# Kernel optimization log

Hardware: AMD Instinct MI355X
Metric: run time of the kernel (lower is better)

Reference implementation:

```python
import math, functools
import jax, jax.numpy as jnp
from jax import lax
import numpy as np

D_MODEL = 1024
BATCH = 4
SEQ = 4096
DEPTH = 4
DEC_BATCH = 8
DEC_SEQ = 64
PAST_LEN = 1024

CHUNK = 64
Q_BLOCK = 128
HEAD_DIM = 64
D_RWKV = D_MODEL // 2
N_RWKV_HEADS = D_RWKV // HEAD_DIM
LORA_DECAY = 64
LORA_ICLR = 64
N_DIFF_HEADS = D_MODEL // (4 * HEAD_DIM)
D_DIFF = N_DIFF_HEADS * 2 * HEAD_DIM
PLE_DIM = 256
NORM_EPS = 1e-6
GN_EPS = 64e-5
SUBLN_EPS = 1e-5
NEG_INF = -1e30
SHIFT_COLS = 3 * D_RWKV + LORA_DECAY + LORA_ICLR
RWKV_SIZES = (D_RWKV, D_RWKV, D_RWKV, LORA_DECAY, LORA_ICLR)
IN_SIZES = (SHIFT_COLS, D_RWKV, D_DIFF, D_DIFF, D_DIFF, D_DIFF, D_MODEL, D_MODEL)
IN_COLS = SHIFT_COLS + D_RWKV + 4 * D_DIFF + 2 * D_MODEL


def _split_points(sizes):
    return [int(s) for s in np.cumsum(sizes)[:-1]]


def rms_norm(x, g, eps=NORM_EPS):
    xf = x.astype(jnp.float32)
    y = xf * lax.rsqrt(jnp.mean(xf * xf, axis=-1, keepdims=True) + eps)
    return (y * g.astype(jnp.float32)).astype(x.dtype)


def head_group_norm(o, g, b):
    mu = jnp.mean(o, axis=-1, keepdims=True)
    var = jnp.mean(jnp.square(o - mu), axis=-1, keepdims=True)
    hn = o.shape[-2:]
    y = (o - mu) * lax.rsqrt(var + GN_EPS)
    y = y * g.astype(jnp.float32).reshape(hn) + b.astype(jnp.float32).reshape(hn)
    return y.reshape(o.shape[:-2] + (hn[0] * hn[1],))


def alibi_slopes():
    return jnp.asarray([2.0 ** (-8.0 * (h + 1) / N_DIFF_HEADS) for h in range(N_DIFF_HEADS)], dtype=jnp.float32)


def diff_attend(q, k, v, q_pos, k_pos, lam):
    s = jnp.einsum('bqhmd,bkhmd->bhmqk', q, k).astype(jnp.float32) * (HEAD_DIM ** -0.5)
    dist = jnp.abs(q_pos[:, None] - k_pos[None, :]).astype(jnp.float32)
    bias = -alibi_slopes()[:, None, None] * dist
    allowed = (k_pos[None, :] // CHUNK) <= (q_pos[:, None] // CHUNK)
    s = jnp.where(allowed, s + bias[:, None], NEG_INF)
    p = jax.nn.softmax(s, axis=-1)
    attn = p[:, :, 0] - lam * p[:, :, 1]
    return jnp.einsum('bhqk,bkhe->bqhe', attn.astype(v.dtype), v)


def prompt_attention(q, k, v, lam):
    b, t = q.shape[:2]
    nb = t // Q_BLOCK
    pos = jnp.arange(t, dtype=jnp.int32)
    qb = jnp.moveaxis(q.reshape((b, nb, Q_BLOCK) + q.shape[2:]), 1, 0)
    pb = pos.reshape(nb, Q_BLOCK)
    ob = lax.map(lambda blk: diff_attend(blk[0], k, v, blk[1], pos, lam), (qb, pb))
    return jnp.moveaxis(ob, 0, 1).reshape((b, t) + ob.shape[3:])


def sample_attention(q, k, v, lam, k_cache, v_cache):
    past, t = k_cache.shape[1], q.shape[1]
    k_all = jnp.concatenate([k_cache.astype(k.dtype), k], axis=1)
    v_all = jnp.concatenate([v_cache.astype(v.dtype), v], axis=1)
    k_pos = jnp.arange(past + t, dtype=jnp.int32)
    return diff_attend(q, k_all, v_all, k_pos[past:], k_pos, lam)


def wkv_scan(r, w, k, v, kk, a, s0):
    def step(S, inp):
        r_t, w_t, k_t, v_t, kk_t, a_t = inp
        S = (S * w_t[:, :, None, :]
             - jnp.einsum('bhvk,bhk->bhv', S, kk_t)[..., None] * (kk_t * a_t)[:, :, None, :]
             + v_t[..., :, None] * k_t[:, :, None, :])
        return S, jnp.einsum('bhvk,bhk->bhv', S, r_t)
    xs = tuple(jnp.moveaxis(u, 1, 0) for u in (r, w, k, v, kk, a))
    s_final, o = lax.scan(step, s0, xs)
    return jnp.moveaxis(o, 0, 1), s_final


def trunk_layer(x, p_emb, lp, layer_idx, shift_prev, wkv_prev, attend):
    b, t, _ = x.shape
    f32 = jnp.float32
    h = rms_norm(x, lp['norm_g'])
    z = h @ lp['w_in']
    z_shift, gate_r, q, k, v, gate_a, mg_r, mg_a = jnp.split(z, _split_points(IN_SIZES), axis=-1)

    z_prev = jnp.concatenate([shift_prev[:, None, :].astype(z.dtype), z_shift[:, :-1]], axis=1)
    zs = z_shift + (z_prev - z_shift) * lp['shift_mu']
    r_, k_, v_, wd, ad = jnp.split(zs, _split_points(RWKV_SIZES), axis=-1)
    w_log = -jax.nn.softplus(-(lp['decay_w0'] + jnp.tanh(wd) @ lp['decay_w2']).astype(f32)) - 0.5
    decay = jnp.exp(-jnp.exp(w_log))
    a = jax.nn.sigmoid((lp['iclr_a0'] + ad @ lp['iclr_a2']).astype(f32))

    def heads(u):
        return u.astype(f32).reshape(b, t, N_RWKV_HEADS, HEAD_DIM)

    kk = heads(k_ * lp['k_k'])
    kk = kk / jnp.maximum(jnp.sqrt(jnp.sum(kk * kk, axis=-1, keepdims=True)), 1e-12)
    kf = k_.astype(f32) * (1.0 + (a - 1.0) * lp['k_a'].astype(f32))
    rh, kh, vh, ah = heads(r_), heads(kf), heads(v_), heads(a)
    o_r, wkv_new = wkv_scan(rh, heads(decay), kh, vh, kk, ah, wkv_prev.astype(f32))
    bonus = jnp.sum(rh * kh * lp['r_k'].astype(f32), axis=-1, keepdims=True) * vh
    o_r = head_group_norm(o_r, lp['lnx_g'], lp['lnx_b']) + bonus.reshape(b, t, D_RWKV)
    o_r = o_r.astype(x.dtype) * jax.nn.silu(gate_r)

    qh = rms_norm(q.reshape(b, t, N_DIFF_HEADS, 2, HEAD_DIM), lp['q_norm_g'])
    kh_a = rms_norm(k.reshape(b, t, N_DIFF_HEADS, 2, HEAD_DIM), lp['k_norm_g'])
    vh_a = v.reshape(b, t, N_DIFF_HEADS, 2 * HEAD_DIM)
    lam_init = 0.8 - 0.6 * math.exp(-0.3 * layer_idx)
    lam = (jnp.exp(jnp.sum(lp['lambda_q1'].astype(f32) * lp['lambda_k1'].astype(f32)))
           - jnp.exp(jnp.sum(lp['lambda_q2'].astype(f32) * lp['lambda_k2'].astype(f32))) + lam_init)
    o_a = attend(qh, kh_a, vh_a, lam)
    o_a = rms_norm(o_a, lp['subln_g'], SUBLN_EPS) * (1.0 - lam_init)
    o_a = o_a.reshape(b, t, D_DIFF) * jax.nn.silu(gate_a)

    u = jax.nn.sigmoid(mg_r) * (o_r @ lp['w_br_r']) + jax.nn.sigmoid(mg_a) * (o_a @ lp['w_br_a'])
    x = x + u @ lp['w_out']
    e = p_emb @ lp['ple_w']
    x = x + e * jax.nn.sigmoid(rms_norm(x, lp['ple_norm_g']) @ lp['ple_gate_w'])
    return x, kh_a, vh_a, wkv_new.astype(x.dtype), z_shift[:, -1]


def setup_inputs(seed: int = 0) -> dict:
    key = jax.random.key(seed)
    ks = iter(jax.random.split(key, 48))
    f32 = jnp.float32

    def nrm(shape, scale):
        return jax.random.normal(next(ks), shape, f32) * scale

    L = DEPTH
    return {
        'x_prompt': nrm((BATCH, SEQ, D_MODEL), 1.0),
        'x_sample': nrm((DEC_BATCH, DEC_SEQ, D_MODEL), 1.0),
        'p_prompt': nrm((DEPTH, BATCH, SEQ, PLE_DIM), 1.0),
        'p_sample': nrm((DEPTH, DEC_BATCH, DEC_SEQ, PLE_DIM), 1.0),
        'cache_k': nrm((L, DEC_BATCH, PAST_LEN, N_DIFF_HEADS, 2, HEAD_DIM), 1.0),
        'cache_v': nrm((L, DEC_BATCH, PAST_LEN, N_DIFF_HEADS, 2 * HEAD_DIM), 1.0),
        'state_wkv': nrm((L, DEC_BATCH, N_RWKV_HEADS, HEAD_DIM, HEAD_DIM), 0.5),
        'state_shift': nrm((L, DEC_BATCH, SHIFT_COLS), 1.0),
        'norm_g': 1.0 + nrm((L, D_MODEL), 0.02),
        'w_in': nrm((L, D_MODEL, IN_COLS), D_MODEL ** -0.5),
        'shift_mu': jax.random.uniform(next(ks), (L, SHIFT_COLS), f32),
        'decay_w0': jax.random.uniform(next(ks), (L, D_RWKV), f32, -3.0, 0.0),
        'decay_w2': nrm((L, LORA_DECAY, D_RWKV), 0.5 * LORA_DECAY ** -0.5),
        'iclr_a0': nrm((L, D_RWKV), 0.5),
        'iclr_a2': nrm((L, LORA_ICLR, D_RWKV), 0.5 * LORA_ICLR ** -0.5),
        'k_k': 0.85 + nrm((L, D_RWKV), 0.05),
        'k_a': 1.0 + nrm((L, D_RWKV), 0.05),
        'r_k': nrm((L, N_RWKV_HEADS, HEAD_DIM), 0.1),
        'lnx_g': 1.0 + nrm((L, D_RWKV), 0.02),
        'lnx_b': nrm((L, D_RWKV), 0.02),
        'q_norm_g': 1.0 + nrm((L, HEAD_DIM), 0.02),
        'k_norm_g': 1.0 + nrm((L, HEAD_DIM), 0.02),
        'lambda_q1': nrm((L, HEAD_DIM), 0.1),
        'lambda_k1': nrm((L, HEAD_DIM), 0.1),
        'lambda_q2': nrm((L, HEAD_DIM), 0.1),
        'lambda_k2': nrm((L, HEAD_DIM), 0.1),
        'subln_g': 1.0 + nrm((L, 2 * HEAD_DIM), 0.02),
        'w_br_r': nrm((L, D_RWKV, D_MODEL), D_RWKV ** -0.5),
        'w_br_a': nrm((L, D_DIFF, D_MODEL), D_DIFF ** -0.5),
        'w_out': nrm((L, D_MODEL, D_MODEL), D_MODEL ** -0.5),
        'ple_w': nrm((L, PLE_DIM, D_MODEL), 0.5 * PLE_DIM ** -0.5),
        'ple_gate_w': nrm((L, D_MODEL, D_MODEL), D_MODEL ** -0.5),
        'ple_norm_g': 1.0 + nrm((L, D_MODEL), 0.02),
    }


def reference(x_prompt, x_sample, p_prompt, p_sample, cache_k, cache_v, state_wkv, state_shift,
              norm_g, w_in, shift_mu, decay_w0, decay_w2, iclr_a0, iclr_a2, k_k, k_a, r_k,
              lnx_g, lnx_b, q_norm_g, k_norm_g, lambda_q1, lambda_k1, lambda_q2, lambda_k2,
              subln_g, w_br_r, w_br_a, w_out, ple_w, ple_gate_w, ple_norm_g):
    y_p, y_s = x_prompt, x_sample
    kp_l, vp_l, wp_l, sp_l, ks_l, vs_l, ws_l, ss_l = [], [], [], [], [], [], [], []
    b_p = x_prompt.shape[0]
    for i in range(DEPTH):
        lp = dict(norm_g=norm_g[i], w_in=w_in[i], shift_mu=shift_mu[i], decay_w0=decay_w0[i],
                  decay_w2=decay_w2[i], iclr_a0=iclr_a0[i], iclr_a2=iclr_a2[i], k_k=k_k[i],
                  k_a=k_a[i], r_k=r_k[i], lnx_g=lnx_g[i], lnx_b=lnx_b[i], q_norm_g=q_norm_g[i],
                  k_norm_g=k_norm_g[i], lambda_q1=lambda_q1[i], lambda_k1=lambda_k1[i],
                  lambda_q2=lambda_q2[i], lambda_k2=lambda_k2[i], subln_g=subln_g[i],
                  w_br_r=w_br_r[i], w_br_a=w_br_a[i], w_out=w_out[i], ple_w=ple_w[i],
                  ple_gate_w=ple_gate_w[i], ple_norm_g=ple_norm_g[i])
        zero_shift = jnp.zeros((b_p, SHIFT_COLS), x_prompt.dtype)
        zero_wkv = jnp.zeros((b_p, N_RWKV_HEADS, HEAD_DIM, HEAD_DIM), jnp.float32)
        y_p, kp, vp, wp, sp = trunk_layer(y_p, p_prompt[i], lp, i, zero_shift, zero_wkv, prompt_attention)
        att_s = functools.partial(sample_attention, k_cache=cache_k[i], v_cache=cache_v[i])
        y_s, ks_, vs_, ws_, ss_ = trunk_layer(y_s, p_sample[i], lp, i, state_shift[i], state_wkv[i], att_s)
        kp_l.append(kp); vp_l.append(vp); wp_l.append(wp); sp_l.append(sp)
        ks_l.append(ks_); vs_l.append(vs_); ws_l.append(ws_); ss_l.append(ss_)
    return (y_p, y_s, jnp.stack(kp_l), jnp.stack(vp_l), jnp.stack(wp_l), jnp.stack(sp_l),
            jnp.stack(ks_l), jnp.stack(vs_l), jnp.stack(ws_l), jnp.stack(ss_l))
```

## Files before the change

kernel.hip:

```cpp
#include <hip/hip_runtime.h>
#include <hip/hip_cooperative_groups.h>
#include <stdint.h>
#include <stdio.h>
namespace cg = cooperative_groups;

#ifndef MEGA
#define MEGA 1
#endif

typedef unsigned short bf16_t;
typedef short bf16x8 __attribute__((ext_vector_type(8)));
typedef short s16x4 __attribute__((ext_vector_type(4)));
typedef float f32x4 __attribute__((ext_vector_type(4)));
typedef float f32x2 __attribute__((ext_vector_type(2)));
typedef float f32x16 __attribute__((ext_vector_type(16)));
typedef unsigned u32x4 __attribute__((ext_vector_type(4)));
typedef unsigned u32x2 __attribute__((ext_vector_type(2)));
typedef __bf16 bfv2 __attribute__((ext_vector_type(2)));

#define DI __device__ __forceinline__
#define XCD_BAR_WORDS 3456
DI int tid_() { int t = threadIdx.x; asm volatile("" : "+v"(t)); return t; }

constexpr int DM = 1024, MP = 16384, MS = 512, MT = 16896, NZ = 6272, NL = 4;
constexpr int C_GR = 1664, C_Q = 2176, C_K = 2688, C_V = 3200, C_GA = 3712, C_MR = 4224, C_MA = 5248;
constexpr int SHC = 1664;
constexpr size_t O_YP = 0, O_YS = 16777216, O_KP = 17301504, O_VP = 50855936, O_WP = 84410368, O_SP = 84934656,
                 O_KS = 84961280, O_VS = 86009856, O_WS = 87058432, O_SS = 88107008;

struct Params {
  const float *xp, *xs, *pp, *ps, *ck, *cv, *swkv, *sshift;
  const float *norm_g, *w_in, *shift_mu, *decay_w0, *decay_w2, *iclr_a0, *iclr_a2, *k_k, *k_a, *r_k, *lnx_g, *lnx_b,
      *qng, *kng, *lq1, *lk1, *lq2, *lk2, *subln_g, *w_br_r, *w_br_a, *w_out, *ple_w, *ple_gate_w, *ple_norm_g;
  float* out;
  bf16_t *wt_in, *wt_brr, *wt_bra, *wt_out, *wt_ple, *wt_gate, *w2t, *a2t;
  bf16_t *hn, *z, *vtp, *vts, *kc, *vct, *o_r, *o_a;
  bf16_t *cPT, *cG, *cRT, *cOI, *cBA;
  unsigned* bar;
  float *ss1, *ss2;
};

DI unsigned pk2(float a, float b) { f32x2 v = {a, b}; bfv2 r = __builtin_convertvector(v, bfv2); return __builtin_bit_cast(unsigned, r); }
DI float bf_lo(unsigned u) { return __uint_as_float(u << 16); }
DI float bf_hi(unsigned u) { return __uint_as_float(u & 0xffff0000u); }
DI float bf1(bf16_t u) { return __uint_as_float(((unsigned)u) << 16); }
DI float sigmoidf_(float x) { return __builtin_amdgcn_rcpf(1.0f + __expf(-x)); }
DI float siluf_(float x) { return x * __builtin_amdgcn_rcpf(1.0f + __expf(-x)); }

DI void tr_tile(const float* __restrict__ src, int ld_src, bf16_t* __restrict__ dst, int ld_dst, float* sm) {
  const int tid = tid_();
  const int r = tid >> 4, c4 = (tid & 15) * 4;
#pragma unroll
  for (int i = 0; i < 4; ++i) {
    const int row = r + 16 * i;
    f32x4 v = *(const f32x4*)(src + (size_t)row * ld_src + c4);
    sm[row * 65 + c4 + 0] = v[0]; sm[row * 65 + c4 + 1] = v[1]; sm[row * 65 + c4 + 2] = v[2]; sm[row * 65 + c4 + 3] = v[3];
  }
  __syncthreads();
  const int n = tid >> 2, ks = (tid & 3) * 16;
  u32x4 o0, o1;
  o0[0] = pk2(sm[(ks + 0) * 65 + n], sm[(ks + 1) * 65 + n]);   o0[1] = pk2(sm[(ks + 2) * 65 + n], sm[(ks + 3) * 65 + n]);
  o0[2] = pk2(sm[(ks + 4) * 65 + n], sm[(ks + 5) * 65 + n]);   o0[3] = pk2(sm[(ks + 6) * 65 + n], sm[(ks + 7) * 65 + n]);
  o1[0] = pk2(sm[(ks + 8) * 65 + n], sm[(ks + 9) * 65 + n]);   o1[1] = pk2(sm[(ks + 10) * 65 + n], sm[(ks + 11) * 65 + n]);
  o1[2] = pk2(sm[(ks + 12) * 65 + n], sm[(ks + 13) * 65 + n]); o1[3] = pk2(sm[(ks + 14) * 65 + n], sm[(ks + 15) * 65 + n]);
  *(u32x4*)(dst + (size_t)n * ld_dst + ks) = o0;
  *(u32x4*)(dst + (size_t)n * ld_dst + ks + 8) = o1;
  __syncthreads();
}

constexpr int WCONV_TILES = 1568 + 128 + 128 + 256 + 64 + 256 + 8 + 8;
DI void wconv_tile(const Params& p, int l, int t, float* sm) {
  const float* src; bf16_t* dst; int K, N;
  if (t < 1568) { src = p.w_in + (size_t)l * 1024 * NZ; dst = p.wt_in; K = 1024; N = NZ; }
  else if ((t -= 1568) < 128) { src = p.w_br_r + (size_t)l * 512 * 1024; dst = p.wt_brr; K = 512; N = 1024; }
  else if ((t -= 128) < 128) { src = p.w_br_a + (size_t)l * 512 * 1024; dst = p.wt_bra; K = 512; N = 1024; }
  else if ((t -= 128) < 256) { src = p.w_out + (size_t)l * 1024 * 1024; dst = p.wt_out; K = 1024; N = 1024; }
  else if ((t -= 256) < 64) { src = p.ple_w + (size_t)l * 256 * 1024; dst = p.wt_ple; K = 256; N = 1024; }
  else if ((t -= 64) < 256) { src = p.ple_gate_w + (size_t)l * 1024 * 1024; dst = p.wt_gate; K = 1024; N = 1024; }
  else if ((t -= 256) < 8) { src = p.decay_w2 + (size_t)l * 64 * 512; dst = p.w2t; K = 64; N = 512; }
  else { t -= 8; src = p.iclr_a2 + (size_t)l * 64 * 512; dst = p.a2t; K = 64; N = 512; }
  const int ntn = N / 64; const int tk = t / ntn, tn = t % ntn;
  tr_tile(src + (size_t)(tk * 64) * N + tn * 64, N, dst + (size_t)(tn * 64) * K + tk * 64, K, sm);
}

DI const float* x_row(const Params& p, int l, int r) {
  if (l == 0) return r < MP ? p.xp + (size_t)r * DM : p.xs + (size_t)(r - MP) * DM;
  return p.out + (size_t)r * DM;
}
DI void cache_item(const Params& p, int l, int c, char* lds) {
  const int tid = tid_();
  if (c < 1024) {
    const float* src = p.ck + (size_t)l * 8 * 1024 * 512 + (size_t)c * 4096 + tid * 16;
// ... 507 lines not shown
    for (int q4 = 0; q4 < 4; ++q4) {
      u32x4 o; o[0] = pk2(x[8 * q4], x[8 * q4 + 1]); o[1] = pk2(x[8 * q4 + 2], x[8 * q4 + 3]); o[2] = pk2(x[8 * q4 + 4], x[8 * q4 + 5]); o[3] = pk2(x[8 * q4 + 6], x[8 * q4 + 7]);
      *(u32x4*)(s_XT + tid * XLD + q4 * 8) = o;
    }
  }
  __syncthreads();
  {
    const f32x4 z4 = (f32x4){0.f, 0.f, 0.f, 0.f};
    bf16_t* gPT = p.cPT + (size_t)item * 4096;
    const float wl_c = s_wl[wave * 16 + l15];
#pragma unroll
    for (int k1t = 0; k1t < 4; ++k1t) {
      f32x4 d = mm16(s_XT + k1t * 16 * XLD, XLD, s_BmT + wave * 16 * XLD, XLD, 1, z4, l15, quad);
      const int k2 = wave * 16 + l15, k1 = k1t * 16 + quad * 4;
      float o[4];
#pragma unroll
      for (int e = 0; e < 4; ++e) o[e] = ((k1 + e == k2 ? 1.f : 0.f) - d[e]) * wl_c;
      u32x2 ov; ov[0] = pk2(o[0], o[1]); ov[1] = pk2(o[2], o[3]);
      *(u32x2*)(gPT + k2 * 64 + k1) = ov;
    }
    bf16_t* gG = p.cG + (size_t)item * 4096;
#pragma unroll
    for (int k2t = 0; k2t < 4; ++k2t) {
      const f32x4 d1 = mm16(s_KpT + k2t * 16 * XLD, XLD, s_VmT + wave * 16 * XLD, XLD, 1, z4, l15, quad);
      const f32x4 d2 = mm16(s_BmT + k2t * 16 * XLD, XLD, s_XT + (64 + wave * 16) * XLD, XLD, 1, z4, l15, quad);
      const int k2 = k2t * 16 + quad * 4, v = wave * 16 + l15;
      const f32x4 wv = *(const f32x4*)(s_wl + k2);
      u32x2 ov; ov[0] = pk2((d1[0] - d2[0]) * wv[0], (d1[1] - d2[1]) * wv[1]); ov[1] = pk2((d1[2] - d2[2]) * wv[2], (d1[3] - d2[3]) * wv[3]);
      *(u32x2*)(gG + v * 64 + k2) = ov;
    }
    bf16_t* gRT = p.cRT + (size_t)item * 2048;
    bf16_t* gOI = p.cOI + (size_t)item * 2048;
#pragma unroll
    for (int ti = 0; ti < 2; ++ti) {
      const f32x4 d = mm16(s_XT + wave * 16 * XLD, XLD, s_Mrb + ti * 16 * XLD, XLD, 1, z4, l15, quad);
      const int t = ti * 16 + l15, k = wave * 16 + quad * 4;
      const u32x2 rv = *(const u32x2*)(s_R + t * 72 + k);
      u32x2 ov; ov[0] = pk2(bf_lo(rv[0]) - d[0], bf_hi(rv[0]) - d[1]); ov[1] = pk2(bf_lo(rv[1]) - d[2], bf_hi(rv[1]) - d[3]);
      *(u32x2*)(gRT + t * 64 + k) = ov;
      const f32x4 e1 = mm16(s_VmT + wave * 16 * XLD, XLD, s_Mrk + ti * 16 * XLD, XLD, 1, z4, l15, quad);
      const f32x4 e2 = mm16(s_XT + (64 + wave * 16) * XLD, XLD, s_Mrb + ti * 16 * XLD, XLD, 1, z4, l15, quad);
      u32x2 oo; oo[0] = pk2(e1[0] - e2[0], e1[1] - e2[1]); oo[1] = pk2(e1[2] - e2[2], e1[3] - e2[3]);
      *(u32x2*)(gOI + t * 64 + k) = oo;
    }
  }
  __syncthreads();
}

DI void rec_item(const Params& p, int l, int item, char* lds) {
  const int tid = tid_(), wave = __builtin_amdgcn_readfirstlane(tid >> 6), lane = tid & 63, l15 = lane & 15, quad = lane >> 4;
  const bool isp = item < 32;
  const int bh = isp ? item : item - 32; const int b = bh >> 3, h = bh & 7;
  const int nch = isp ? 128 : 2; const int cid0 = isp ? bh * 128 : NCH_P + bh * 2;
  const int row0 = isp ? b * 4096 : MP + b * 64;
  bf16_t* Sb = (bf16_t*)lds;
  {
    const int v = wave * 16 + l15;
    f32x4 a0[4];
    if (isp) {
#pragma unroll
      for (int nk = 0; nk < 4; ++nk) a0[nk] = (f32x4){0.f, 0.f, 0.f, 0.f};
    } else {
      const float* sp = p.swkv + (((size_t)(l * 8 + b) * 8 + h) * 64 + v) * 64;
#pragma unroll
      for (int nk = 0; nk < 4; ++nk) a0[nk] = *(const f32x4*)(sp + nk * 16 + quad * 4);
    }
#pragma unroll
    for (int nk = 0; nk < 4; ++nk) { u32x2 o; o[0] = pk2(a0[nk][0], a0[nk][1]); o[1] = pk2(a0[nk][2], a0[nk][3]); *(u32x2*)(Sb + v * 72 + nk * 16 + quad * 4) = o; }
  }
  __syncthreads();
  const int nmain = nch - 2;
  if (wave < 2) {
    struct PS { bf16x8 pt[4][2]; u32x2 gv[2][4]; };
    auto ldp = [&](PS& s, int c) {
      const int cc = c < nch ? c : nch - 1;
      const size_t cid = (size_t)(cid0 + cc);
      const bf16_t* gPT = p.cPT + cid * 4096; const bf16_t* gG = p.cG + cid * 4096;
#pragma unroll
      for (int nk = 0; nk < 4; ++nk) {
#pragma unroll
        for (int ks = 0; ks < 2; ++ks) s.pt[nk][ks] = *(const bf16x8*)(gPT + (nk * 16 + l15) * 64 + ks * 32 + quad * 8);
#pragma unroll
        for (int v2 = 0; v2 < 2; ++v2) s.gv[v2][nk] = *(const u32x2*)(gG + ((wave * 2 + v2) * 16 + l15) * 64 + nk * 16 + quad * 4);
      }
    };
    f32x4 acc[2][4];
    auto step = [&](PS& s, int c) {
      const int buf = c & 1;
#pragma unroll
      for (int v2 = 0; v2 < 2; ++v2) {
        const int v = (wave * 2 + v2) * 16 + l15;
        bf16x8 sf[2];
#pragma unroll
        for (int ks = 0; ks < 2; ++ks) sf[ks] = *(const bf16x8*)(Sb + (buf * 64 + v) * 72 + ks * 32 + quad * 8);
#pragma unroll
        for (int nk = 0; nk < 4; ++nk) {
          f32x4 a = (f32x4){bf_lo(s.gv[v2][nk][0]), bf_hi(s.gv[v2][nk][0]), bf_lo(s.gv[v2][nk][1]), bf_hi(s.gv[v2][nk][1])};
#pragma unroll
          for (int ks = 0; ks < 2; ++ks) a = __builtin_amdgcn_mfma_f32_16x16x32_bf16(s.pt[nk][ks], sf[ks], a, 0, 0, 0);
          acc[v2][nk] = a;
        }
      }
      ldp(s, c + 3);
#pragma unroll
      for (int v2 = 0; v2 < 2; ++v2) {
        const int v = (wave * 2 + v2) * 16 + l15;
#pragma unroll
        for (int nk = 0; nk < 4; ++nk) { u32x2 ov; ov[0] = pk2(acc[v2][nk][0], acc[v2][nk][1]); ov[1] = pk2(acc[v2][nk][2], acc[v2][nk][3]); *(u32x2*)(Sb + ((buf ^ 1) * 64 + v) * 72 + nk * 16 + quad * 4) = ov; }
      }
      asm volatile("s_waitcnt lgkmcnt(0)" ::: "memory"); __builtin_amdgcn_s_barrier(); asm volatile("" ::: "memory");
    };
    PS s0, s1, s2;
    ldp(s0, 0); ldp(s1, 1); ldp(s2, 2);
#pragma unroll 1
    for (int c = 0; c < nmain; c += 3) { step(s0, c); step(s1, c + 1); step(s2, c + 2); }
    step(s0, nmain); step(s1, nmain + 1);
#pragma unroll
    for (int v2 = 0; v2 < 2; ++v2) {
      const int v = (wave * 2 + v2) * 16 + l15;
      float* so = (isp ? p.out + O_WP + (((size_t)(l * 4 + b) * 8 + h) * 64 + v) * 64 : p.out + O_WS + (((size_t)(l * 8 + b) * 8 + h) * 64 + v) * 64);
#pragma unroll
      for (int nk = 0; nk < 4; ++nk) *(f32x4*)(so + nk * 16 + quad * 4) = acc[v2][nk];
    }
  } else {
    struct CS { bf16x8 rt[2]; u32x2 oi[4], ba[4], gt[4]; };
    const int tok = (wave - 2) * 16 + l15;
    auto ldc = [&](CS& s, int c) {
      const int cc = c < nch ? c : nch - 1;
      const size_t cid = (size_t)(cid0 + cc); const size_t row = (size_t)(row0 + cc * 32 + tok);
#pragma unroll
      for (int ks = 0; ks < 2; ++ks) s.rt[ks] = *(const bf16x8*)(p.cRT + cid * 2048 + tok * 64 + ks * 32 + quad * 8);
#pragma unroll
      for (int vt = 0; vt < 4; ++vt) {
        s.oi[vt] = *(const u32x2*)(p.cOI + cid * 2048 + tok * 64 + vt * 16 + quad * 4);
        s.ba[vt] = *(const u32x2*)(p.cBA + cid * 2048 + tok * 64 + vt * 16 + quad * 4);
        s.gt[vt] = *(const u32x2*)(p.z + row * NZ + C_GR + h * 64 + vt * 16 + quad * 4);
      }
    };
    const float* lg = p.lnx_g + l * 512 + h * 64;
    f32x4 lgv[4];
#pragma unroll
    for (int vt = 0; vt < 4; ++vt) lgv[vt] = *(const f32x4*)(lg + vt * 16 + quad * 4);
    auto step = [&](CS& s, int c) {
      const int buf = c & 1; const size_t row = (size_t)(row0 + c * 32 + tok);
      f32x4 ao[4];
#pragma unroll
      for (int vt = 0; vt < 4; ++vt) {
        f32x4 a = (f32x4){bf_lo(s.oi[vt][0]), bf_hi(s.oi[vt][0]), bf_lo(s.oi[vt][1]), bf_hi(s.oi[vt][1])};
#pragma unroll
        for (int ks = 0; ks < 2; ++ks) {
          const bf16x8 sa = *(const bf16x8*)(Sb + (buf * 64 + vt * 16 + l15) * 72 + ks * 32 + quad * 8);
          a = __builtin_amdgcn_mfma_f32_16x16x32_bf16(sa, s.rt[ks], a, 0, 0, 0);
        }
        ao[vt] = a;
      }
      float sm = 0.f;
#pragma unroll
      for (int vt = 0; vt < 4; ++vt) sm += (ao[vt][0] + ao[vt][1]) + (ao[vt][2] + ao[vt][3]);
      sm += __shfl_xor(sm, 16); sm += __shfl_xor(sm, 32);
      const float mean = sm * (1.0f / 64.0f);
      float vr = 0.f;
#pragma unroll
      for (int vt = 0; vt < 4; ++vt)
#pragma unroll
        for (int e = 0; e < 4; ++e) { const float d = ao[vt][e] - mean; vr += d * d; }
      vr += __shfl_xor(vr, 16); vr += __shfl_xor(vr, 32);
      const float rstd = rsqrtf(vr * (1.0f / 64.0f) + 64e-5f);
#pragma unroll
      for (int vt = 0; vt < 4; ++vt) {
        const int vv = vt * 16 + quad * 4;
        const f32x4 g4 = lgv[vt];
        const float y0 = ((ao[vt][0] - mean) * rstd * g4[0] + bf_lo(s.ba[vt][0])) * bf_lo(s.gt[vt][0]);
        const float y1 = ((ao[vt][1] - mean) * rstd * g4[1] + bf_hi(s.ba[vt][0])) * bf_hi(s.gt[vt][0]);
        const float y2 = ((ao[vt][2] - mean) * rstd * g4[2] + bf_lo(s.ba[vt][1])) * bf_lo(s.gt[vt][1]);
        const float y3 = ((ao[vt][3] - mean) * rstd * g4[3] + bf_hi(s.ba[vt][1])) * bf_hi(s.gt[vt][1]);
        u32x2 ov; ov[0] = pk2(y0, y1); ov[1] = pk2(y2, y3);
        *(u32x2*)(p.o_r + row * 512 + h * 64 + vv) = ov;
      }
      ldc(s, c + 3);
      asm volatile("s_waitcnt lgkmcnt(0)" ::: "memory"); __builtin_amdgcn_s_barrier(); asm volatile("" ::: "memory");
    };
    CS s0, s1, s2;
    ldc(s0, 0); ldc(s1, 1); ldc(s2, 2);
#pragma unroll 1
    for (int c = 0; c < nmain; c += 3) { step(s0, c); step(s1, c + 1); step(s2, c + 2); }
    step(s0, nmain); step(s1, nmain + 1);
  }
  __syncthreads();
}
DI void phase_chunk(const Params& p, int l, char* lds) {
  for (int it = blockIdx.x; it < NCH; it += gridDim.x) chunk_item(p, l, it, lds);
  zero_f32(p.ss1, MT);
}

constexpr int ALD = 72;
DI void attn_item(const Params& p, int l, int item, char* lds) {
  const int tid = tid_(), wave = __builtin_amdgcn_readfirstlane(tid >> 6), lane = tid & 63;
  const int m = wave & 1, qh = wave >> 1, q = lane & 31, hh = lane >> 5;
  bf16_t* Ks = (bf16_t*)lds;
  bf16_t* Vs = Ks + 2 * 64 * ALD;
  float* xb = (float*)lds;
  bool samp; int b, h, nch, qrow0, qpos0;
  if (item < 32) { samp = true; b = item >> 2; h = item & 3; nch = 17; qrow0 = MP + b * 64; qpos0 = 1024; }
  else { samp = false; const int a = item - 32; const int qc = 63 - (a >> 4); const int bh = a & 15; b = bh >> 2; h = bh & 3; nch = qc + 1; qrow0 = b * 4096 + qc * 64; qpos0 = qc * 64; }
  bf16x8 qf[4];
  {
    const bf16_t* qp = p.z + (size_t)(qrow0 + qh * 32 + q) * NZ + C_Q + h * 128 + m * 64;
#pragma unroll
    for (int ks = 0; ks < 4; ++ks) qf[ks] = *(const bf16x8*)(qp + ks * 16 + hh * 8);
  }
  const float slope = exp2f(-2.0f * (float)(h + 1));
  const float LOG2E = 1.4426950408889634f;
  const float c1 = 0.125f * LOG2E, sl2 = slope * LOG2E;
  const float qposf = (float)(qpos0 + qh * 32 + q);
  f32x16 O[4];
#pragma unroll
  for (int i = 0; i < 4; ++i)
#pragma unroll
    for (int e = 0; e < 16; ++e) O[i][e] = 0.f;
  float mrun = -1e30f, lrun = 0.f;
  u32x4 rk[4], rv[4];
  auto gload = [&](int j) {
    const bf16_t* kb; size_t kld; const bf16_t* vb; size_t vld;
    if (!samp) { kb = p.z + (size_t)(b * 4096 + j * 64) * NZ + C_K + h * 128; kld = NZ; vb = p.vtp + (size_t)((b * 4 + h) * 128) * 4096 + j * 64; vld = 4096; }
    else if (j < 16) { kb = p.kc + (size_t)(b * 1024 + j * 64) * 512 + h * 128; kld = 512; vb = p.vct + (size_t)((b * 4 + h) * 128) * 1024 + j * 64; vld = 1024; }
    else { kb = p.z + (size_t)(MP + b * 64) * NZ + C_K + h * 128; kld = NZ; vb = p.vts + (size_t)((b * 4 + h) * 128) * 64; vld = 64; }
#pragma unroll
    for (int i = 0; i < 4; ++i) {
      const int c = tid + 256 * i;
      const int mm = c >> 9, key = (c >> 3) & 63, d8 = (c & 7) * 8;
      rk[i] = *(const u32x4*)(kb + (size_t)key * kld + mm * 64 + d8);
      const int vd = c >> 3, k8 = (c & 7) * 8;
      rv[i] = *(const u32x4*)(vb + (size_t)vd * vld + k8);
    }
  };
  auto sstore = [&]() {
#pragma unroll
    for (int i = 0; i < 4; ++i) {
      const int c = tid + 256 * i;
      const int mm = c >> 9, key = (c >> 3) & 63, d8 = (c & 7) * 8;
      *(u32x4*)(Ks + (mm * 64 + key) * ALD + d8) = rk[i];
      const int vd = c >> 3, k8 = (c & 7) * 8;
      *(u32x4*)(Vs + vd * ALD + k8) = rv[i];
    }
  };
  gload(0); sstore(); __syncthreads();
  for (int j = 0; j < nch; ++j) {
    if (j + 1 < nch) gload(j + 1);
    f32x16 s[2];
#pragma unroll
    for (int kt = 0; kt < 2; ++kt) {
#pragma unroll
      for (int e = 0; e < 16; ++e) s[kt][e] = 0.f;
#pragma unroll
      for (int ks = 0; ks < 4; ++ks) {
        const bf16x8 kf = *(const bf16x8*)(Ks + (m * 64 + kt * 32 + q) * ALD + ks * 16 + hh * 8);
        s[kt] = __builtin_amdgcn_mfma_f32_32x32x16_bf16(kf, qf[ks], s[kt], 0, 0, 0);
// ... 48 lines not shown
  }
  const float ltot = lrun + __shfl_xor(lrun, 32);
  const float inv = 1.0f / ltot;
#pragma unroll
  for (int i = 0; i < 4; ++i)
#pragma unroll
    for (int e = 0; e < 16; ++e) O[i][e] *= inv;
  if (m == 1) {
#pragma unroll
    for (int vt = 0; vt < 4; ++vt)
#pragma unroll
      for (int e = 0; e < 16; ++e) { const int vd = vt * 32 + (e & 3) + 8 * (e >> 2) + 4 * hh; xb[(qh * 128 + vd) * 32 + q] = O[vt][e]; }
  }
  __syncthreads();
  if (m == 0) {
    float d1 = 0.f, d2 = 0.f;
    for (int i = 0; i < 64; ++i) { d1 += p.lq1[l * 64 + i] * p.lk1[l * 64 + i]; d2 += p.lq2[l * 64 + i] * p.lk2[l * 64 + i]; }
    const float lam_init = 0.8f - 0.6f * __expf(-0.3f * (float)l);
    const float lam = __expf(d1) - __expf(d2) + lam_init;
    float ss = 0.f;
#pragma unroll
    for (int vt = 0; vt < 4; ++vt)
#pragma unroll
      for (int e = 0; e < 16; ++e) {
        const int vd = vt * 32 + (e & 3) + 8 * (e >> 2) + 4 * hh;
        const float o2 = xb[(qh * 128 + vd) * 32 + q];
        const float o = O[vt][e] - lam * o2; O[vt][e] = o; ss += o * o;
      }
    ss += __shfl_xor(ss, 32);
    const float rstd = rsqrtf(ss * (1.0f / 128.0f) + 1e-5f) * (1.0f - lam_init);
    const size_t row = (size_t)(qrow0 + qh * 32 + q);
    const float* sg = p.subln_g + l * 128;
#pragma unroll
    for (int vt = 0; vt < 4; ++vt)
#pragma unroll
      for (int e4 = 0; e4 < 4; ++e4) {
        const int vd = vt * 32 + 8 * e4 + 4 * hh;
        const u32x2 gu = *(const u32x2*)(p.z + row * NZ + C_GA + h * 128 + vd);
        const f32x4 gv = *(const f32x4*)(sg + vd);
        const float y0 = O[vt][4 * e4 + 0] * rstd * gv[0] * bf_lo(gu[0]);
        const float y1 = O[vt][4 * e4 + 1] * rstd * gv[1] * bf_hi(gu[0]);
        const float y2 = O[vt][4 * e4 + 2] * rstd * gv[2] * bf_lo(gu[1]);
        const float y3 = O[vt][4 * e4 + 3] * rstd * gv[3] * bf_hi(gu[1]);
        u32x2 ov; ov[0] = pk2(y0, y1); ov[1] = pk2(y2, y3);
        *(u32x2*)(p.o_a + row * 512 + h * 128 + vd) = ov;
      }
  }
  __syncthreads();
}

DI void phase_mix(const Params& p, int l, char* lds) {
  __shared__ int s_next;
  if (blockIdx.x < 96) rec_item(p, l, blockIdx.x, lds);
  unsigned* ctr = p.bar + XCD_BAR_WORDS + 64 * l;
  for (;;) {
    __syncthreads();
    if (threadIdx.x == 0) s_next = (int)atomicAdd(ctr, 1u);
    __syncthreads();
    const int it = s_next;
    if (it >= 1056) break;
    attn_item(p, l, it, lds);
  }
}

DI void phase_merge(const Params& p, int l, char* lds) {
  const int tid = tid_(), wave = __builtin_amdgcn_readfirstlane(tid >> 6), lane = tid & 63;
  const int wm = wave >> 1, wn = wave & 1, l15 = lane & 15, quad = lane >> 4;
  for (int r = 0;; ++r) {
    const int g = xcd_tile(r, 132 * 8); if (g < 0) break;
    int mt, nt; tile_decode(g, 132, 8, mt, nt);
    f32x4 a1[4][4]; zero_acc(a1);
    gemm_dma(a1, p.o_r + (size_t)mt * 128 * 512, 512, p.wt_brr + (size_t)nt * 128 * 512, 512, 512, lds);
    u32x2 pk[4][4];
#pragma unroll
    for (int mi = 0; mi < 4; ++mi) {
      const int R = mt * 128 + wm * 64 + mi * 16 + l15;
#pragma unroll
      for (int ni = 0; ni < 4; ++ni) {
        const int c = nt * 128 + wn * 64 + ni * 16 + quad * 4;
        const u32x2 g1 = *(const u32x2*)(p.z + (size_t)R * NZ + C_MR + c);
        const f32x4 v1 = a1[mi][ni];
        pk[mi][ni][0] = pk2(bf_lo(g1[0]) * v1[0], bf_hi(g1[0]) * v1[1]);
        pk[mi][ni][1] = pk2(bf_lo(g1[1]) * v1[2], bf_hi(g1[1]) * v1[3]);
      }
    }
    zero_acc(a1);
    gemm_dma(a1, p.o_a + (size_t)mt * 128 * 512, 512, p.wt_bra + (size_t)nt * 128 * 512, 512, 512, lds);
#pragma unroll
    for (int mi = 0; mi < 4; ++mi) {
      const int R = mt * 128 + wm * 64 + mi * 16 + l15;
#pragma unroll
      for (int ni = 0; ni < 4; ++ni) {
        const int c = nt * 128 + wn * 64 + ni * 16 + quad * 4;
        const u32x2 g2 = *(const u32x2*)(p.z + (size_t)R * NZ + C_MA + c);
        const f32x4 v2 = a1[mi][ni]; const u32x2 u1 = pk[mi][ni];
        u32x2 o;
        o[0] = pk2(bf_lo(u1[0]) + bf_lo(g2[0]) * v2[0], bf_hi(u1[0]) + bf_hi(g2[0]) * v2[1]);
        o[1] = pk2(bf_lo(u1[1]) + bf_lo(g2[1]) * v2[2], bf_hi(u1[1]) + bf_hi(g2[1]) * v2[3]);
        *(u32x2*)(p.hn + (size_t)R * DM + c) = o;
      }
    }
  }
}
DI void phase_out(const Params& p, int l, char* lds) {
  const int tid = tid_(), wave = __builtin_amdgcn_readfirstlane(tid >> 6), lane = tid & 63;
  const int wm = wave >> 1, wn = wave & 1, l15 = lane & 15, quad = lane >> 4;
  for (int r = 0;; ++r) {
    const int g = xcd_tile(r, 132 * 8); if (g < 0) break;
    int mt, nt; tile_decode(g, 132, 8, mt, nt);
    f32x4 acc[4][4]; zero_acc(acc);
    gemm_dma(acc, p.hn + (size_t)mt * 128 * DM, DM, p.wt_out + (size_t)nt * 128 * DM, DM, DM, lds);
#pragma unroll
    for (int mi = 0; mi < 4; ++mi) {
// ... 112 lines not shown
    unsigned* bar = b.bar;
    __builtin_amdgcn_s_waitcnt(0);
    unsigned nloc = b.st[0], nx = b.st[1];
    if (nloc == 0u) { xcd_barrier_complete(bar, b.x, nloc, nx); b.st[0] = nloc; b.st[1] = nx; }
    const unsigned old = xb_add(&bar[XB_XSUB(b.x)], 1u);
    const unsigned gen = old / nloc;
    if (old + 1u == (gen + 1u) * nloc) {
      __builtin_amdgcn_fence(__ATOMIC_RELEASE, "agent");
      asm volatile("s_waitcnt vmcnt(0)" ::: "memory");
      const unsigned og = xb_add(&bar[XB_TOP], 1u);
      const unsigned tg = og / nx;
      if (og + 1u == (tg + 1u) * nx) xb_add(&bar[XB_TOPGEN], 1u);
      else XB_SPIN(xb_ld(&bar[XB_TOPGEN]) == tg, bar);
      __builtin_amdgcn_fence(__ATOMIC_ACQUIRE, "agent");
      xb_add(&bar[XB_XGEN(b.x)], 1u);
      asm volatile("s_waitcnt vmcnt(0)" ::: "memory");
    } else {
      XB_SPIN(xb_ld(&bar[XB_XGEN(b.x)]) == gen, bar);
      __builtin_amdgcn_fence(__ATOMIC_ACQUIRE, "agent");
      asm volatile("s_waitcnt vmcnt(0)" ::: "memory");
    }
  }
  __syncthreads();
}
constexpr int LDS_BYTES = 73728;
DI void run_phase(const Params& p, int ph, int l, char* lds) {
  switch (ph) {
    case 1: phase_norm0(p, lds); break;
    case 2: phase_gemm_in(p, l, lds); break;
    case 3: phase_mix(p, l, lds); break;
    case 4: phase_merge(p, l, lds); break;
    case 5: phase_out(p, l, lds); break;
    case 6: break;
    case 7: phase_ple(p, l, lds); break;
    case 8: phase_chunk(p, l, lds); break;
  }
}

#if MEGA
__global__ void __launch_bounds__(256, 2) k_mega(Params p) {
  __shared__ __attribute__((aligned(16))) char lds[LDS_BYTES];
  __shared__ uint4 xb_words;
  cg::grid_group grid = cg::this_grid();
  if (threadIdx.x == 0) xb_words = make_uint4(0u, 0u, 0u, 0u);
  __syncthreads();
  const XcdBarrier xb = xcd_barrier_post(p.bar, (volatile LAS unsigned*)&xb_words);
  phase_norm0(p, lds);
  grid.sync();
#pragma unroll 1
  for (int l = 0; l < NL; ++l) {
    phase_gemm_in(p, l, lds); xcd_barrier(xb);
    phase_chunk(p, l, lds); xcd_barrier(xb);
    phase_mix(p, l, lds); xcd_barrier(xb);
    phase_merge(p, l, lds); xcd_barrier(xb);
    phase_out(p, l, lds); xcd_barrier(xb);
    phase_ple(p, l, lds); if (l + 1 < NL) xcd_barrier(xb);
  }
}
#else
template <int PH>
__global__ void __launch_bounds__(256, 2) k_phase(Params p, int l) {
  __shared__ __attribute__((aligned(16))) char lds[LDS_BYTES];
  run_phase(p, PH, l, lds);
}
#endif

extern "C" void kernel_launch(void* const* d_in, const int* in_sizes, int n_in, void* d_out, int out_size, void* d_ws, size_t ws_size,
                              hipStream_t stream) {
  Params p{};
  const float** pf = (const float**)&p;
  for (int i = 0; i < 33; ++i) pf[i] = (const float*)d_in[i];
  p.out = (float*)d_out;
  char* w = (char*)d_ws; size_t off = 0;
  auto take = [&](size_t bytes) { char* r = w + off; off += (bytes + 255) & ~(size_t)255; return (bf16_t*)r; };
  p.ss1 = (float*)take((size_t)MT * 4); p.ss2 = (float*)take((size_t)MT * 4);
  p.bar = (unsigned*)take((size_t)(XCD_BAR_WORDS + 64 * NL) * 4);
  p.wt_in = take((size_t)NZ * 1024 * 2);
  p.wt_brr = take((size_t)1024 * 512 * 2);
  p.wt_bra = take((size_t)1024 * 512 * 2);
  p.wt_out = take((size_t)1024 * 1024 * 2);
  p.wt_ple = take((size_t)1024 * 256 * 2);
  p.wt_gate = take((size_t)1024 * 1024 * 2);
  p.w2t = take((size_t)512 * 64 * 2);
  p.a2t = take((size_t)512 * 64 * 2);
  p.z = take((size_t)MT * NZ * 2);
  p.vtp = take((size_t)16 * 128 * 4096 * 2);
  p.vts = take((size_t)32 * 128 * 64 * 2);
  p.kc = take((size_t)8 * 1024 * 512 * 2);
  p.vct = take((size_t)32 * 128 * 1024 * 2);
  p.o_r = take((size_t)MT * 512 * 2);
  p.o_a = take((size_t)MT * 512 * 2);
  p.hn = take((size_t)MT * DM * 2);
  p.cPT = p.hn;
  p.cG = take((size_t)NCH * 4096 * 2);
  p.cRT = take((size_t)NCH * 2048 * 2);
  p.cOI = take((size_t)NCH * 2048 * 2);
  p.cBA = take((size_t)NCH * 2048 * 2);
  if (off > ws_size) { fprintf(stderr, "workspace too small: need %zu have %zu\n", off, ws_size); return; }
#if MEGA
  hipMemsetAsync(p.bar, 0, (size_t)(XCD_BAR_WORDS + 64 * NL) * 4, stream);
  static int grid_blocks = 0;
  if (!grid_blocks) {
    int dev = 0, cus = 0, per_cu = 0;
    hipGetDevice(&dev);
    hipDeviceGetAttribute(&cus, hipDeviceAttributeMultiprocessorCount, dev);
    hipOccupancyMaxActiveBlocksPerMultiprocessor(&per_cu, k_mega, 256, 0);
    if (per_cu > 2) per_cu = 2;
    grid_blocks = cus * per_cu;
  }
  void* args[] = {&p};
  hipError_t e = hipLaunchCooperativeKernel((void*)k_mega, dim3(grid_blocks), dim3(256), args, 0, stream);
  if (e != hipSuccess) fprintf(stderr, "cooperative launch failed: %s (grid %d)\n", hipGetErrorString(e), grid_blocks);
#else
  const int G = 512;
  for (int l = 0; l < NL; ++l) {
    k_phase<1><<<G, 256, 0, stream>>>(p, l);
    k_phase<2><<<G, 256, 0, stream>>>(p, l);
    k_phase<8><<<G, 256, 0, stream>>>(p, l);
    k_phase<3><<<G, 256, 0, stream>>>(p, l);
    k_phase<4><<<G, 256, 0, stream>>>(p, l);
    k_phase<5><<<G, 256, 0, stream>>>(p, l);
    k_phase<6><<<G, 256, 0, stream>>>(p, l);
    k_phase<7><<<G, 256, 0, stream>>>(p, l);
  }
#endif
}
```

Measured before the change: 4.429 ms.

## Split RWKV state recurrence from output computation into separate parallel phase

The recurrence item no longer computes per-chunk outputs inline. It now writes every intermediate chunk state to a global buffer. A new grid-wide phase_o then computes the group-normed, gated RWKV outputs for all chunks in parallel, which removes output work and a block barrier from the serial critical path. The attention work queue is also split into eight per-XCD counters with a reordered item mapping, which improves locality and reduces atomic contention. The cost is extra global traffic for the states plus an additional grid barrier per layer.

```diff
diff --git a/kernel.hip b/kernel.hip
--- a/kernel.hip
+++ b/kernel.hip
@@ -38,6 +38,7 @@
   bf16_t *cPT, *cG, *cRT, *cOI, *cBA;
   unsigned* bar;
   float *ss1, *ss2;
+  bf16_t* gS;
 };
 
 DI unsigned pk2(float a, float b) { f32x2 v = {a, b}; bfv2 r = __builtin_convertvector(v, bfv2); return __builtin_bit_cast(unsigned, r); }
@@ -651,25 +652,30 @@
   const bool isp = item < 32;
   const int bh = isp ? item : item - 32; const int b = bh >> 3, h = bh & 7;
   const int nch = isp ? 128 : 2; const int cid0 = isp ? bh * 128 : NCH_P + bh * 2;
-  const int row0 = isp ? b * 4096 : MP + b * 64;
   bf16_t* Sb = (bf16_t*)lds;
-  {
-    const int v = wave * 16 + l15;
-    f32x4 a0[4];
-    if (isp) {
-#pragma unroll
-      for (int nk = 0; nk < 4; ++nk) a0[nk] = (f32x4){0.f, 0.f, 0.f, 0.f};
-    } else {
-      const float* sp = p.swkv + (((size_t)(l * 8 + b) * 8 + h) * 64 + v) * 64;
-#pragma unroll
-      for (int nk = 0; nk < 4; ++nk) a0[nk] = *(const f32x4*)(sp + nk * 16 + quad * 4);
-    }
-#pragma unroll
-    for (int nk = 0; nk < 4; ++nk) { u32x2 o; o[0] = pk2(a0[nk][0], a0[nk][1]); o[1] = pk2(a0[nk][2], a0[nk][3]); *(u32x2*)(Sb + v * 72 + nk * 16 + quad * 4) = o; }
-  }
-  __syncthreads();
-  const int nmain = nch - 2;
+  const unsigned lbase = (unsigned)(size_t)(LASP char*)lds;
+  __syncthreads();
   if (wave < 2) {
+    f32x4 acc[2][4];
+#pragma unroll
+    for (int v2 = 0; v2 < 2; ++v2) {
+      const int v = (wave * 2 + v2) * 16 + l15;
+      if (isp) {
+#pragma unroll
+        for (int nk = 0; nk < 4; ++nk) acc[v2][nk] = (f32x4){0.f, 0.f, 0.f, 0.f};
+      } else {
+        const float* sp = p.swkv + (((size_t)(l * 8 + b) * 8 + h) * 64 + v) * 64;
+#pragma unroll
+        for (int nk = 0; nk < 4; ++nk) acc[v2][nk] = *(const f32x4*)(sp + nk * 16 + quad * 4);
+      }
+#pragma unroll
+      for (int nk = 0; nk < 4; ++nk) {
+        u32x2 o; o[0] = pk2(acc[v2][nk][0], acc[v2][nk][1]); o[1] = pk2(acc[v2][nk][2], acc[v2][nk][3]);
+        *(u32x2*)(Sb + v * 72 + nk * 16 + quad * 4) = o;
+        *(u32x2*)(p.gS + (size_t)cid0 * 4096 + v * 64 + nk * 16 + quad * 4) = o;
+      }
+    }
+    const int nmain = nch - 2;
     struct PS { bf16x8 pt[4][2]; u32x2 gv[2][4]; };
     auto ldp = [&](PS& s, int c) {
       const int cc = c < nch ? c : nch - 1;
@@ -683,31 +689,37 @@
         for (int v2 = 0; v2 < 2; ++v2) s.gv[v2][nk] = *(const u32x2*)(gG + ((wave * 2 + v2) * 16 + l15) * 64 + nk * 16 + quad * 4);
       }
     };
-    f32x4 acc[2][4];
     auto step = [&](PS& s, int c) {
       const int buf = c & 1;
+      bf16x8 sf[2][2];
+      {
+        const unsigned sad = lbase + (unsigned)(((buf * 64 + wave * 32 + l15) * 72 + quad * 8) * 2);
+        asm volatile("ds_read_b128 %0, %4\n\tds_read_b128 %1, %4 offset:64\n\tds_read_b128 %2, %4 offset:2304\n\tds_read_b128 %3, %4 offset:2368\n\ts_waitcnt lgkmcnt(0)"
+                     : "=&v"(sf[0][0]), "=&v"(sf[0][1]), "=&v"(sf[1][0]), "=&v"(sf[1][1]) : "v"(sad) : "memory");
+      }
+#pragma unroll
+      for (int v2 = 0; v2 < 2; ++v2) {
+#pragma unroll
+        for (int nk = 0; nk < 4; ++nk) {
+          f32x4 a = (f32x4){bf_lo(s.gv[v2][nk][0]), bf_hi(s.gv[v2][nk][0]), bf_lo(s.gv[v2][nk][1]), bf_hi(s.gv[v2][nk][1])};
+#pragma unroll
+          for (int ks = 0; ks < 2; ++ks) a = __builtin_amdgcn_mfma_f32_16x16x32_bf16(s.pt[nk][ks], sf[v2][ks], a, 0, 0, 0);
+          acc[v2][nk] = a;
+        }
+      }
+      ldp(s, c + 3);
+      const size_t scid = (c + 1 < nch) ? (size_t)(cid0 + c + 1) : (size_t)NCH;
 #pragma unroll
       for (int v2 = 0; v2 < 2; ++v2) {
         const int v = (wave * 2 + v2) * 16 + l15;
-        bf16x8 sf[2];
-#pragma unroll
-        for (int ks = 0; ks < 2; ++ks) sf[ks] = *(const bf16x8*)(Sb + (buf * 64 + v) * 72 + ks * 32 + quad * 8);
 #pragma unroll
         for (int nk = 0; nk < 4; ++nk) {
-          f32x4 a = (f32x4){bf_lo(s.gv[v2][nk][0]), bf_hi(s.gv[v2][nk][0]), bf_lo(s.gv[v2][nk][1]), bf_hi(s.gv[v2][nk][1])};
-#pragma unroll
-          for (int ks = 0; ks < 2; ++ks) a = __builtin_amdgcn_mfma_f32_16x16x32_bf16(s.pt[nk][ks], sf[ks], a, 0, 0, 0);
-          acc[v2][nk] = a;
+          u32x2 ov; ov[0] = pk2(acc[v2][nk][0], acc[v2][nk][1]); ov[1] = pk2(acc[v2][nk][2], acc[v2][nk][3]);
+          *(u32x2*)(Sb + ((buf ^ 1) * 64 + v) * 72 + nk * 16 + quad * 4) = ov;
+          *(u32x2*)(p.gS + scid * 4096 + v * 64 + nk * 16 + quad * 4) = ov;
         }
       }
-      ldp(s, c + 3);
-#pragma unroll
-      for (int v2 = 0; v2 < 2; ++v2) {
-        const int v = (wave * 2 + v2) * 16 + l15;
-#pragma unroll
-        for (int nk = 0; nk < 4; ++nk) { u32x2 ov; ov[0] = pk2(acc[v2][nk][0], acc[v2][nk][1]); ov[1] = pk2(acc[v2][nk][2], acc[v2][nk][3]); *(u32x2*)(Sb + ((buf ^ 1) * 64 + v) * 72 + nk * 16 + quad * 4) = ov; }
-      }
-      asm volatile("s_waitcnt lgkmcnt(0)" ::: "memory"); __builtin_amdgcn_s_barrier(); asm volatile("" ::: "memory");
+      asm volatile("s_waitcnt lgkmcnt(0)" ::: "memory");
     };
     PS s0, s1, s2;
     ldp(s0, 0); ldp(s1, 1); ldp(s2, 2);
@@ -721,71 +733,60 @@
 #pragma unroll
       for (int nk = 0; nk < 4; ++nk) *(f32x4*)(so + nk * 16 + quad * 4) = acc[v2][nk];
     }
-  } else {
-    struct CS { bf16x8 rt[2]; u32x2 oi[4], ba[4], gt[4]; };
-    const int tok = (wave - 2) * 16 + l15;
-    auto ldc = [&](CS& s, int c) {
-      const int cc = c < nch ? c : nch - 1;
-      const size_t cid = (size_t)(cid0 + cc); const size_t row = (size_t)(row0 + cc * 32 + tok);
-#pragma unroll
-      for (int ks = 0; ks < 2; ++ks) s.rt[ks] = *(const bf16x8*)(p.cRT + cid * 2048 + tok * 64 + ks * 32 + quad * 8);
-#pragma unroll
-      for (int vt = 0; vt < 4; ++vt) {
-        s.oi[vt] = *(const u32x2*)(p.cOI + cid * 2048 + tok * 64 + vt * 16 + quad * 4);
-        s.ba[vt] = *(const u32x2*)(p.cBA + cid * 2048 + tok * 64 + vt * 16 + quad * 4);
-        s.gt[vt] = *(const u32x2*)(p.z + row * NZ + C_GR + h * 64 + vt * 16 + quad * 4);
-      }
-    };
+  }
+  __syncthreads();
+}
+DI void phase_o(const Params& p, int l) {
+  const int tid = tid_(), wave = __builtin_amdgcn_readfirstlane(tid >> 6), lane = tid & 63, l15 = lane & 15, quad = lane >> 4;
+  for (int pi = blockIdx.x; pi < NCH / 2; pi += gridDim.x) {
+    const int cid = pi * 2 + (wave >> 1);
+    const bool isp = cid < NCH_P;
+    int bh, c;
+    if (isp) { bh = cid >> 7; c = cid & 127; } else { const int j = cid - NCH_P; bh = j >> 1; c = j & 1; }
+    const int b = bh >> 3, h = bh & 7;
+    const int tok = (wave & 1) * 16 + l15;
+    const size_t row = (size_t)((isp ? b * 4096 : MP + b * 64) + c * 32 + tok);
+    bf16x8 rt[2], sa[4][2]; u32x2 oi[4], ba[4], gt[4];
+#pragma unroll
+    for (int ks = 0; ks < 2; ++ks) rt[ks] = *(const bf16x8*)(p.cRT + (size_t)cid * 2048 + tok * 64 + ks * 32 + quad * 8);
+#pragma unroll
+    for (int vt = 0; vt < 4; ++vt) {
+#pragma unroll
+      for (int ks = 0; ks < 2; ++ks) sa[vt][ks] = *(const bf16x8*)(p.gS + (size_t)cid * 4096 + (vt * 16 + l15) * 64 + ks * 32 + quad * 8);
+      oi[vt] = *(const u32x2*)(p.cOI + (size_t)cid * 2048 + tok * 64 + vt * 16 + quad * 4);
+      ba[vt] = *(const u32x2*)(p.cBA + (size_t)cid * 2048 + tok * 64 + vt * 16 + quad * 4);
+      gt[vt] = *(const u32x2*)(p.z + row * NZ + C_GR + h * 64 + vt * 16 + quad * 4);
+    }
+    f32x4 ao[4];
+#pragma unroll
+    for (int vt = 0; vt < 4; ++vt) {
+      f32x4 a = (f32x4){bf_lo(oi[vt][0]), bf_hi(oi[vt][0]), bf_lo(oi[vt][1]), bf_hi(oi[vt][1])};
+#pragma unroll
+      for (int ks = 0; ks < 2; ++ks) a = __builtin_amdgcn_mfma_f32_16x16x32_bf16(sa[vt][ks], rt[ks], a, 0, 0, 0);
+      ao[vt] = a;
+    }
+    float sm = 0.f, sq = 0.f;
+#pragma unroll
+    for (int vt = 0; vt < 4; ++vt)
+#pragma unroll
+      for (int e = 0; e < 4; ++e) { sm += ao[vt][e]; sq += ao[vt][e] * ao[vt][e]; }
+    { const float a1 = __shfl_xor(sm, 16), b1 = __shfl_xor(sq, 16); sm += a1; sq += b1; }
+    { const float a1 = __shfl_xor(sm, 32), b1 = __shfl_xor(sq, 32); sm += a1; sq += b1; }
+    const float mean = sm * (1.0f / 64.0f);
+    const float rstd = rsqrtf(fmaxf(sq * (1.0f / 64.0f) - mean * mean, 0.f) + 64e-5f);
     const float* lg = p.lnx_g + l * 512 + h * 64;
-    f32x4 lgv[4];
-#pragma unroll
-    for (int vt = 0; vt < 4; ++vt) lgv[vt] = *(const f32x4*)(lg + vt * 16 + quad * 4);
-    auto step = [&](CS& s, int c) {
-      const int buf = c & 1; const size_t row = (size_t)(row0 + c * 32 + tok);
-      f32x4 ao[4];
-#pragma unroll
-      for (int vt = 0; vt < 4; ++vt) {
-        f32x4 a = (f32x4){bf_lo(s.oi[vt][0]), bf_hi(s.oi[vt][0]), bf_lo(s.oi[vt][1]), bf_hi(s.oi[vt][1])};
-#pragma unroll
-        for (int ks = 0; ks < 2; ++ks) {
-          const bf16x8 sa = *(const bf16x8*)(Sb + (buf * 64 + vt * 16 + l15) * 72 + ks * 32 + quad * 8);
-          a = __builtin_amdgcn_mfma_f32_16x16x32_bf16(sa, s.rt[ks], a, 0, 0, 0);
-        }
-        ao[vt] = a;
-      }
-      float sm = 0.f;
-#pragma unroll
-      for (int vt = 0; vt < 4; ++vt) sm += (ao[vt][0] + ao[vt][1]) + (ao[vt][2] + ao[vt][3]);
-      sm += __shfl_xor(sm, 16); sm += __shfl_xor(sm, 32);
-      const float mean = sm * (1.0f / 64.0f);
-      float vr = 0.f;
-#pragma unroll
-      for (int vt = 0; vt < 4; ++vt)
-#pragma unroll
-        for (int e = 0; e < 4; ++e) { const float d = ao[vt][e] - mean; vr += d * d; }
-      vr += __shfl_xor(vr, 16); vr += __shfl_xor(vr, 32);
-      const float rstd = rsqrtf(vr * (1.0f / 64.0f) + 64e-5f);
-#pragma unroll
-      for (int vt = 0; vt < 4; ++vt) {
-        const int vv = vt * 16 + quad * 4;
-        const f32x4 g4 = lgv[vt];
-        const float y0 = ((ao[vt][0] - mean) * rstd * g4[0] + bf_lo(s.ba[vt][0])) * bf_lo(s.gt[vt][0]);
-        const float y1 = ((ao[vt][1] - mean) * rstd * g4[1] + bf_hi(s.ba[vt][0])) * bf_hi(s.gt[vt][0]);
-        const float y2 = ((ao[vt][2] - mean) * rstd * g4[2] + bf_lo(s.ba[vt][1])) * bf_lo(s.gt[vt][1]);
-        const float y3 = ((ao[vt][3] - mean) * rstd * g4[3] + bf_hi(s.ba[vt][1])) * bf_hi(s.gt[vt][1]);
-        u32x2 ov; ov[0] = pk2(y0, y1); ov[1] = pk2(y2, y3);
-        *(u32x2*)(p.o_r + row * 512 + h * 64 + vv) = ov;
-      }
-      ldc(s, c + 3);
-      asm volatile("s_waitcnt lgkmcnt(0)" ::: "memory"); __builtin_amdgcn_s_barrier(); asm volatile("" ::: "memory");
-    };
-    CS s0, s1, s2;
-    ldc(s0, 0); ldc(s1, 1); ldc(s2, 2);
-#pragma unroll 1
-    for (int c = 0; c < nmain; c += 3) { step(s0, c); step(s1, c + 1); step(s2, c + 2); }
-    step(s0, nmain); step(s1, nmain + 1);
-  }
-  __syncthreads();
+#pragma unroll
+    for (int vt = 0; vt < 4; ++vt) {
+      const int vv = vt * 16 + quad * 4;
+      const f32x4 g4 = *(const f32x4*)(lg + vv);
+      const float y0 = ((ao[vt][0] - mean) * rstd * g4[0] + bf_lo(ba[vt][0])) * bf_lo(gt[vt][0]);
+      const float y1 = ((ao[vt][1] - mean) * rstd * g4[1] + bf_hi(ba[vt][0])) * bf_hi(gt[vt][0]);
+      const float y2 = ((ao[vt][2] - mean) * rstd * g4[2] + bf_lo(ba[vt][1])) * bf_lo(gt[vt][1]);
+      const float y3 = ((ao[vt][3] - mean) * rstd * g4[3] + bf_hi(ba[vt][1])) * bf_hi(gt[vt][1]);
+      u32x2 ov; ov[0] = pk2(y0, y1); ov[1] = pk2(y2, y3);
+      *(u32x2*)(p.o_r + row * 512 + h * 64 + vv) = ov;
+    }
+  }
 }
 DI void phase_chunk(const Params& p, int l, char* lds) {
   for (int it = blockIdx.x; it < NCH; it += gridDim.x) chunk_item(p, l, it, lds);
@@ -800,8 +801,9 @@
   bf16_t* Vs = Ks + 2 * 64 * ALD;
   float* xb = (float*)lds;
   bool samp; int b, h, nch, qrow0, qpos0;
-  if (item < 32) { samp = true; b = item >> 2; h = item & 3; nch = 17; qrow0 = MP + b * 64; qpos0 = 1024; }
-  else { samp = false; const int a = item - 32; const int qc = 63 - (a >> 4); const int bh = a & 15; b = bh >> 2; h = bh & 3; nch = qc + 1; qrow0 = b * 4096 + qc * 64; qpos0 = qc * 64; }
+  const int xq = item & 7, tk = item >> 3;
+  if (tk < 4) { samp = true; const int bhs = xq + 8 * tk; b = bhs >> 2; h = bhs & 3; nch = 17; qrow0 = MP + b * 64; qpos0 = 1024; }
+  else { samp = false; const int kk = tk - 4; const int qc = 63 - (kk >> 1); const int bh = xq + 8 * (kk & 1); b = bh >> 2; h = bh & 3; nch = qc + 1; qrow0 = b * 4096 + qc * 64; qpos0 = qc * 64; }
   bf16x8 qf[4];
   {
     const bf16_t* qp = p.z + (size_t)(qrow0 + qh * 32 + q) * NZ + C_Q + h * 128 + m * 64;
@@ -956,13 +958,13 @@
 DI void phase_mix(const Params& p, int l, char* lds) {
   __shared__ int s_next;
   if (blockIdx.x < 96) rec_item(p, l, blockIdx.x, lds);
-  unsigned* ctr = p.bar + XCD_BAR_WORDS + 64 * l;
+  unsigned* ctr = p.bar + XCD_BAR_WORDS + 64 * l + (blockIdx.x & 7);
   for (;;) {
     __syncthreads();
-    if (threadIdx.x == 0) s_next = (int)atomicAdd(ctr, 1u);
+    if (threadIdx.x == 0) { const int k = (int)atomicAdd(ctr, 1u); s_next = k < 132 ? k * 8 + (int)(blockIdx.x & 7) : 1 << 20; }
     __syncthreads();
     const int it = s_next;
-    if (it >= 1056) break;
+    if (it >= (1 << 20)) break;
     attn_item(p, l, it, lds);
   }
 }
@@ -1181,6 +1183,7 @@
     phase_gemm_in(p, l, lds); xcd_barrier(xb);
     phase_chunk(p, l, lds); xcd_barrier(xb);
     phase_mix(p, l, lds); xcd_barrier(xb);
+    phase_o(p, l); xcd_barrier(xb);
     phase_merge(p, l, lds); xcd_barrier(xb);
     phase_out(p, l, lds); xcd_barrier(xb);
     phase_ple(p, l, lds); if (l + 1 < NL) xcd_barrier(xb);
@@ -1202,6 +1205,7 @@
   p.out = (float*)d_out;
   char* w = (char*)d_ws; size_t off = 0;
   auto take = [&](size_t bytes) { char* r = w + off; off += (bytes + 255) & ~(size_t)255; return (bf16_t*)r; };
+  p.gS = take((size_t)(NCH + 1) * 4096 * 2);
   p.ss1 = (float*)take((size_t)MT * 4); p.ss2 = (float*)take((size_t)MT * 4);
   p.bar = (unsigned*)take((size_t)(XCD_BAR_WORDS + 64 * NL) * 4);
   p.wt_in = take((size_t)NZ * 1024 * 2);
```

New measurement: 4.401 ms. No clear change (-0.6%).
